# Kernel optimization log

Hardware: AMD Instinct MI355X
Metric: run time of the kernel (lower is better)

Reference implementation:

```python
import jax, jax.numpy as jnp
from jax import lax

D_MODEL = 1024
BATCH = 8
SEQ = 2048
DEPTH = 1
DEC_BATCH = 32
DEC_SEQ = 1
PAST_LEN = 16384

HEAD_DIM = 64
ATTN_GROUPS = ((128, 1), (512, 4), (2048, 16))
N_GROUPS = 3
HG = 4
N_ATTN_HEADS = N_GROUPS * HG
ATTN_WIDTH = N_ATTN_HEADS * HEAD_DIM
ATTN_OUT_WIDTH = HG * HEAD_DIM
BAND = 128
RWKV_N = 64
RWKV_WIDTH = D_MODEL // 2
RWKV_HEADS = RWKV_WIDTH // RWKV_N
DECAY_LORA = 64
AAA_LORA = 64
GATE_LORA = 128
SHIFT_WIDTH = 3 * RWKV_WIDTH + DECAY_LORA + AAA_LORA + GATE_LORA
D_FF = 4 * D_MODEL
IN_WIDTH = 3 * ATTN_WIDTH + SHIFT_WIDTH + 2 * D_MODEL
NORM_EPS = 1e-6
GN_EPS = 64e-5
NEG_INF = -1e30


def rms_norm(x, g):
    xf = x.astype(jnp.float32)
    y = xf * lax.rsqrt(jnp.mean(xf * xf, axis=-1, keepdims=True) + NORM_EPS)
    return (y * g.astype(jnp.float32)).astype(x.dtype)


def alibi_slopes():
    h = jnp.arange(1, N_ATTN_HEADS + 1, dtype=jnp.float32)
    return jnp.exp2(-8.0 * h / N_ATTN_HEADS)


def dilated_attn_prompt(q, k, v, dil, slopes):
    B, S, H, Dh = q.shape
    f32 = jnp.float32
    span = dil * BAND
    Sp = -(-S // span) * span
    L = Sp // dil
    nb = L // BAND

    def to_blocks(t):
        t = jnp.pad(t.astype(f32), ((0, 0), (0, Sp - S), (0, 0), (0, 0)))
        t = t.reshape(B, L, dil, H, Dh).transpose(0, 2, 1, 3, 4)
        return t.reshape(B, dil, nb, BAND, H, Dh)

    def with_prev(t):
        prev = jnp.concatenate([jnp.zeros_like(t[:, :, :1]), t[:, :, :-1]], axis=2)
        return jnp.concatenate([prev, t], axis=3)

    qb, kb, vb = to_blocks(q), to_blocks(k), to_blocks(v)
    k2, v2 = with_prev(kb), with_prev(vb)
    s = jnp.einsum('brnqhd,brnkhd->brnhqk', qb, k2) * (HEAD_DIM ** -0.5)
    qi = jnp.arange(BAND)[:, None]
    kj = jnp.arange(2 * BAND)[None, :]
    delta = BAND + qi - kj
    band = (delta >= 0) & (delta <= BAND)
    valid = band[None] & ((jnp.arange(nb)[:, None, None] > 0) | (kj[None] >= BAND))
    bias = -slopes[:, None, None] * (delta * dil).astype(f32)[None]
    s = jnp.where(valid[None, None, :, None], s + bias, NEG_INF)
    lse = jax.nn.logsumexp(s, axis=-1)
    p = jnp.exp(s - lse[..., None])
    o = jnp.einsum('brnhqk,brnkhd->brnqhd', p, v2)
    o = o.reshape(B, dil, L, H, Dh).transpose(0, 2, 1, 3, 4).reshape(B, Sp, H, Dh)[:, :S]
    lse = lse.transpose(0, 1, 2, 4, 3).reshape(B, dil, L, H).transpose(0, 2, 1, 3).reshape(B, Sp, H)[:, :S]
    return o, lse


def dilated_attn_sample(q, k_new, v_new, kv_buf, dil, slopes):
    B, T, H, Dh = q.shape
    f32 = jnp.float32
    Lb = kv_buf.shape[1]
    k_all = jnp.concatenate([kv_buf[:, :, 0].astype(f32), k_new.astype(f32)], axis=1)
    v_all = jnp.concatenate([kv_buf[:, :, 1].astype(f32), v_new.astype(f32)], axis=1)
    m = jnp.arange(BAND + 1)
    idx = Lb + jnp.arange(T)[:, None] - dil * m[None, :]
    valid = idx >= 0
    idx = jnp.maximum(idx, 0)
    kg = k_all[:, idx]
    vg = v_all[:, idx]
    s = jnp.einsum('bthd,btmhd->bthm', q.astype(f32), kg) * (HEAD_DIM ** -0.5)
    s = s - slopes[None, None, :, None] * (m * dil).astype(f32)[None, None, None, :]
    s = jnp.where(valid[None, :, None, :], s, NEG_INF)
    lse = jax.nn.logsumexp(s, axis=-1)
    p = jnp.exp(s - lse[..., None])
    o = jnp.einsum('bthm,btmhd->bthd', p, vg)
    return o, lse


def wkv_scan(r, decay, k, v, a_vec, b_vec, S0):
    def step(S, inp):
        r_t, w_t, k_t, v_t, a_t, b_t = inp
        sa = jnp.einsum('bhvk,bhk->bhv', S, a_t)
        S = S * w_t[:, :, None, :] + sa[..., None] * b_t[:, :, None, :] + v_t[..., None] * k_t[:, :, None, :]
        y = jnp.einsum('bhvk,bhk->bhv', S, r_t)
        return S, y
    xs = tuple(t.transpose(1, 0, 2, 3) for t in (r, decay, k, v, a_vec, b_vec))
    S, ys = lax.scan(step, S0.astype(jnp.float32), xs)
    return ys.transpose(1, 0, 2, 3), S


def rwkv_mix(zb, S0, w):
    B, T, _ = zb.shape
    H, N, R = RWKV_HEADS, RWKV_N, RWKV_WIDTH
    zf = zb.astype(jnp.float32)
    r, k, v, zw, za, zg = jnp.split(zf, [R, 2 * R, 3 * R, 3 * R + DECAY_LORA, 3 * R + DECAY_LORA + AAA_LORA], axis=-1)
    w_log = -jax.nn.softplus(-(w['w0'] + jnp.tanh(zw) @ w['w_lora_up'])) - 0.5
    decay = jnp.exp(-jnp.exp(w_log))
    a = jax.nn.sigmoid(w['a0'] + za @ w['a_lora_up'])
    g = jax.nn.sigmoid(zg) @ w['g_lora_up']
    kk = (k * w['k_k']).reshape(B, T, H, N)
    kk = kk / jnp.maximum(jnp.sqrt(jnp.sum(kk * kk, axis=-1, keepdims=True)), 1e-12)
    k = k * (1.0 + (a - 1.0) * w['k_a'])
    hd = lambda t: t.reshape(B, T, H, N)
    r_h, k_h, v_h, a_h, d_h = hd(r), hd(k), hd(v), hd(a), hd(decay)
    y, S = wkv_scan(r_h, d_h, k_h, v_h, -kk, kk * a_h, S0)
    mu = jnp.mean(y, axis=-1, keepdims=True)
    var = jnp.mean(jnp.square(y - mu), axis=-1, keepdims=True)
    yn = ((y - mu) * lax.rsqrt(var + GN_EPS)).reshape(B, T, R) * w['gn_g'] + w['gn_b']
    bonus = (jnp.sum(r_h * k_h * w['r_k'], axis=-1, keepdims=True) * v_h).reshape(B, T, R)
    return ((yn + bonus) * g).astype(zb.dtype), S


def block(x, kv_bufs, S0, shift_prev, w):
    B, T, _ = x.shape
    h = rms_norm(x, w['norm1_g'])
    z = h @ w['w_in']
    za, zb, zg = jnp.split(z, [3 * ATTN_WIDTH, 3 * ATTN_WIDTH + SHIFT_WIDTH], axis=-1)
    q, k, v = [t.reshape(B, T, N_ATTN_HEADS, HEAD_DIM) for t in jnp.split(za, 3, axis=-1)]
    slopes = alibi_slopes()
    outs, lses, kv_new = [], [], []
    for gi, (win, dil) in enumerate(ATTN_GROUPS):
        sl = slice(gi * HG, (gi + 1) * HG)
        qg, kg, vg = q[:, :, sl], k[:, :, sl], v[:, :, sl]
        if kv_bufs is None:
            o, l = dilated_attn_prompt(qg, kg, vg, dil, slopes[sl])
            rows = min(win, T)
            kv_new.append(jnp.stack([kg[:, T - rows:], vg[:, T - rows:]], axis=2))
        else:
            o, l = dilated_attn_sample(qg, kg, vg, kv_bufs[gi], dil, slopes[sl])
            kv_new.append(jnp.stack([kg, vg], axis=2))
        outs.append(o)
        lses.append(l)
    wts = jax.nn.softmax(jnp.stack(lses), axis=0)
    attn = jnp.sum(wts[..., None] * jnp.stack(outs), axis=0).reshape(B, T, ATTN_OUT_WIDTH).astype(x.dtype)
    z_prev = jnp.concatenate([shift_prev[:, None].astype(zb.dtype), zb[:, :-1]], axis=1)
    zb_mix = zb + (z_prev - zb) * w['mu_shift']
    rwkv, S = rwkv_mix(zb_mix, S0, w)
    gate = jax.nn.sigmoid((zg + w['b_gate']).astype(jnp.float32))
    gate_a, gate_b = gate[..., :D_MODEL], gate[..., D_MODEL:]
    merged = gate_a * (attn @ w['w_proj_a']) + gate_b * (rwkv @ w['w_proj_b'])
    x = x + merged.astype(x.dtype) @ w['w_out']
    hm = rms_norm(x, w['norm2_g'])
    x = x + jnp.square(jax.nn.relu(hm @ w['w_up'])) @ w['w_down']
    return x, kv_new[0], kv_new[1], kv_new[2], S, zb[:, -1]


def setup_inputs(seed: int = 0) -> dict:
    key = jax.random.key(seed)
    ks = list(jax.random.split(key, 40))
    f32 = jnp.float32

    def nrm(i, shape, scale):
        return scale * jax.random.normal(ks[i], shape, f32)

    def unif(i, shape, lo, hi):
        return jax.random.uniform(ks[i], shape, f32, lo, hi)

    Dd = DEPTH
    buf = lambda win: min(win, PAST_LEN)
    return {
        "x_prompt": nrm(0, (BATCH, SEQ, D_MODEL), 1.0),
        "x_sample": nrm(1, (DEC_BATCH, DEC_SEQ, D_MODEL), 1.0),
        "cache_kv_w128": nrm(2, (Dd, DEC_BATCH, buf(128), 2, HG, HEAD_DIM), 1.0),
        "cache_kv_w512": nrm(3, (Dd, DEC_BATCH, buf(512), 2, HG, HEAD_DIM), 1.0),
        "cache_kv_w2048": nrm(4, (Dd, DEC_BATCH, buf(2048), 2, HG, HEAD_DIM), 1.0),
        "state_wkv": nrm(5, (Dd, DEC_BATCH, RWKV_HEADS, RWKV_N, RWKV_N), 0.3),
        "state_shift": nrm(6, (Dd, DEC_BATCH, SHIFT_WIDTH), 1.0),
        "norm1_g": 1.0 + nrm(7, (Dd, D_MODEL), 0.05),
        "w_in": nrm(8, (Dd, D_MODEL, IN_WIDTH), D_MODEL ** -0.5),
        "b_gate": nrm(9, (Dd, 2 * D_MODEL), 0.1),
        "mu_shift": unif(10, (Dd, SHIFT_WIDTH), 0.0, 1.0),
        "w0": unif(11, (Dd, RWKV_WIDTH), -6.0, -0.5),
        "w_lora_up": nrm(12, (Dd, DECAY_LORA, RWKV_WIDTH), DECAY_LORA ** -0.5),
        "a0": nrm(13, (Dd, RWKV_WIDTH), 0.5),
        "a_lora_up": nrm(14, (Dd, AAA_LORA, RWKV_WIDTH), AAA_LORA ** -0.5),
        "g_lora_up": nrm(15, (Dd, GATE_LORA, RWKV_WIDTH), GATE_LORA ** -0.5),
        "k_k": 0.85 + nrm(16, (Dd, RWKV_WIDTH), 0.05),
        "k_a": 1.0 + nrm(17, (Dd, RWKV_WIDTH), 0.05),
        "r_k": nrm(18, (Dd, RWKV_HEADS, RWKV_N), 0.3),
        "gn_g": 1.0 + nrm(19, (Dd, RWKV_WIDTH), 0.05),
        "gn_b": nrm(20, (Dd, RWKV_WIDTH), 0.02),
        "w_proj_a": nrm(21, (Dd, ATTN_OUT_WIDTH, D_MODEL), ATTN_OUT_WIDTH ** -0.5),
        "w_proj_b": nrm(22, (Dd, RWKV_WIDTH, D_MODEL), RWKV_WIDTH ** -0.5),
        "w_out": nrm(23, (Dd, D_MODEL, D_MODEL), D_MODEL ** -0.5),
        "norm2_g": 1.0 + nrm(24, (Dd, D_MODEL), 0.05),
        "w_up": nrm(25, (Dd, D_MODEL, D_FF), D_MODEL ** -0.5),
        "w_down": nrm(26, (Dd, D_FF, D_MODEL), D_FF ** -0.5),
        "normf_g": 1.0 + nrm(27, (D_MODEL,), 0.05),
    }


def reference(x_prompt, x_sample, cache_kv_w128, cache_kv_w512, cache_kv_w2048, state_wkv, state_shift,
              norm1_g, w_in, b_gate, mu_shift, w0, w_lora_up, a0, a_lora_up, g_lora_up, k_k, k_a, r_k,
              gn_g, gn_b, w_proj_a, w_proj_b, w_out, norm2_g, w_up, w_down, normf_g):
    B = x_prompt.shape[0]
    xp, xs = x_prompt, x_sample
    per_p, per_s = [], []
    for l in range(DEPTH):
        w = dict(norm1_g=norm1_g[l], w_in=w_in[l], b_gate=b_gate[l], mu_shift=mu_shift[l], w0=w0[l],
                 w_lora_up=w_lora_up[l], a0=a0[l], a_lora_up=a_lora_up[l], g_lora_up=g_lora_up[l],
                 k_k=k_k[l], k_a=k_a[l], r_k=r_k[l], gn_g=gn_g[l], gn_b=gn_b[l], w_proj_a=w_proj_a[l],
                 w_proj_b=w_proj_b[l], w_out=w_out[l], norm2_g=norm2_g[l], w_up=w_up[l], w_down=w_down[l])
        S0p = jnp.zeros((B, RWKV_HEADS, RWKV_N, RWKV_N), jnp.float32)
        sh0p = jnp.zeros((B, SHIFT_WIDTH), xp.dtype)
        out_p = block(xp, None, S0p, sh0p, w)
        xp = out_p[0]
        per_p.append(out_p[1:])
        out_s = block(xs, (cache_kv_w128[l], cache_kv_w512[l], cache_kv_w2048[l]), state_wkv[l], state_shift[l], w)
        xs = out_s[0]
        per_s.append(out_s[1:])
    y_prompt = rms_norm(xp, normf_g)
    y_sample = rms_norm(xs, normf_g)
    kv128_p = jnp.stack([e[0] for e in per_p])
    kv512_p = jnp.stack([e[1] for e in per_p])
    kv2048_p = jnp.stack([e[2] for e in per_p])
    wkv_p = jnp.stack([e[3] for e in per_p])
    shift_p = jnp.stack([e[4] for e in per_p])
# ... rest of the reference not shown
```

## Files before the change

### kernel.hip

```cpp
#include <hip/hip_runtime.h>
#include <hip/hip_cooperative_groups.h>
#include <cstdio>
#include <cstdint>
namespace cg = cooperative_groups;
namespace pg8 {
#define PG8_LAS __attribute__((address_space(3)))
typedef unsigned short bf16_t;
typedef short bf16x8 __attribute__((ext_vector_type(8)));
typedef float f32x4 __attribute__((ext_vector_type(4)));
typedef unsigned u32x4 __attribute__((ext_vector_type(4)));
constexpr int BM = 256, BK = 64, HALF = 128, HTB = HALF * BK * 2  , STAGE_BYTES = 8 * HTB, NXCD = 8, WGM = 8;

__host__ __device__ __forceinline__ int lds_byte(int r, int c) { const int st = (r >> 4) * 2 + (c >> 5), rr = r & 15, cc = c & 31, ob = rr * 64 + cc * 2; return st * 1024 + (ob ^ (((ob >> 9) & 1) << 5)); }
__host__ __device__ __forceinline__ void stage_rc(int b, int& R, int& C) { const int st = b / 1024, sb = b % 1024, swz = sb ^ (((sb >> 9) & 1) << 5); R = (st >> 1) * 16 + swz / 64; C = (st & 1) * 32 + (swz % 64) / 2; }
__host__ __device__ __forceinline__ int perm32(int rho) { const int n = rho >> 4, i = rho & 15; return 8 * (i >> 2) + 4 * n + (i & 3); }

struct Unit { int pm, pn; };
struct Gemm { const bf16_t* A; const bf16_t* Bt; int M, N, K; };

struct StaticOrder {
    int nM, nN, nwg, G, c;
    __host__ __device__ void init(int M, int N, int G_, int c_) { nM = M / BM; nN = N / BM; nwg = nM * nN; G = G_; c = c_; }
    __host__ __device__ bool next(int i, Unit& u) const {
        const long L = (long)i * G + c; if (L >= nwg) return false;
// ... 573 lines not shown
    LAS float* pw = lg + 128; LAS float* pa = pw + 64; LAS float* pg = pa + 64;
    LAS float* sR = pg + 64; LAS float* sW = sR + 64; LAS float* sK = sW + 64; LAS float* sV = sK + 64; LAS float* sA = sV + 64; LAS float* sB = sA + 64; LAS float* sG = sB + 64; LAS float* sY = sG + 64; LAS float* sC = sY + 64;
    const float* zb = ZS + (size_t)b * NIN_ + QKVW; const float* pv = state_shift + (size_t)b * ZBW;
    if (tid < 448) { int col; if (tid < 192) col = (tid >> 6) * 512 + h * 64 + (tid & 63); else col = 1536 + (tid - 192);
        const float cur = zb[col], prv = pv[col]; const float mx = cur + (prv - cur) * w.mu[col];
        if (tid < 64) xr[tid] = mx; else if (tid < 128) xk[tid - 64] = mx; else if (tid < 192) xv[tid - 128] = mx; else if (tid < 256) lw[tid - 192] = tanhf(mx); else if (tid < 320) la[tid - 256] = mx; else lg[tid - 320] = sigm(mx); }
    __syncthreads();
    if (tid < 192) { const int which = tid >> 6, nn = tid & 63, c = h * 64 + nn; float acc = 0.f;
        if (which == 0) {
#pragma unroll 16
            for (int j = 0; j < 64; ++j) acc += lw[j] * w.wl[j * 512 + c]; pw[nn] = acc; }
        else if (which == 1) {
#pragma unroll 16
            for (int j = 0; j < 64; ++j) acc += la[j] * w.al[j * 512 + c]; pa[nn] = acc; }
        else {
#pragma unroll 16
            for (int j = 0; j < 128; ++j) acc += lg[j] * w.gl[j * 512 + c]; pg[nn] = acc; } }
    __syncthreads();
    if (wid == 0) { const int c = h * 64 + lane; const float r = xr[lane], k = xk[lane], v = xv[lane];
        const float dec = decay_of(w.w0[c], pw[lane]); const float a = sigm(w.a0[c] + pa[lane]);
        const float kkr = k * w.k_k[c]; const float nrm = fmaxf(sqrtf(wave_sum(kkr * kkr)), 1e-12f); const float kk = kkr / nrm;
        const float kp = k * (1.f + (a - 1.f) * w.k_a[c]); const float cs = wave_sum(r * kp * w.r_k[c]);
        sR[lane] = r; sW[lane] = dec; sK[lane] = kp; sV[lane] = v; sA[lane] = -kk; sB[lane] = kk * a; sG[lane] = pg[lane]; if (lane == 0) sC[0] = cs; }
    __syncthreads();
    { const int row = tid >> 3, kq = tid & 7; const float* S0 = state_wkv + ((size_t)(b * 8 + h) * 64 + row) * 64 + 8 * kq; float s[8];
      const f32x4 s0 = *(const f32x4*)S0, s1 = *(const f32x4*)(S0 + 4); s[0] = s0[0]; s[1] = s0[1]; s[2] = s0[2]; s[3] = s0[3]; s[4] = s1[0]; s[5] = s1[1]; s[6] = s1[2]; s[7] = s1[3];
      float dot = 0.f;
#pragma unroll
      for (int i = 0; i < 8; ++i) dot += s[i] * sA[8 * kq + i];
      const float sa = red8(dot); const float vv = sV[row]; float yp = 0.f;
#pragma unroll
      for (int i = 0; i < 8; ++i) { s[i] = s[i] * sW[8 * kq + i] + sa * sB[8 * kq + i] + vv * sK[8 * kq + i]; yp += s[i] * sR[8 * kq + i]; }
      const float y = red8(yp); float* So = out + O_WKVS + ((size_t)(b * 8 + h) * 64 + row) * 64 + 8 * kq;
      *(f32x4*)So = (f32x4){s[0], s[1], s[2], s[3]}; *(f32x4*)(So + 4) = (f32x4){s[4], s[5], s[6], s[7]};
      if (kq == 0) sY[row] = y; }
    __syncthreads();
    if (wid == 0) { const int c = h * 64 + lane; const float y = sY[lane]; const float mu = wave_sum(y) * (1.f / 64.f); const float dv = y - mu; const float var = wave_sum(dv * dv) * (1.f / 64.f);
        const float yn = dv * rsqrtf(var + GN_EPS) * w.gn_g[c] + w.gn_b[c]; RWS[(size_t)b * 512 + c] = (bf16_t)f2bf((yn + sC[0] * sV[lane]) * sG[lane]); }
    __syncthreads();
}

constexpr int RC_P = 0, RC_P2 = 2048, RC_Q = 4096, RC_Q2 = 5120, RC_BK = 6144, RC_VT = 10240, RC_DC = 12288, RC_BYTES = 12544;
constexpr int PS = 68;
constexpr int PR_XR = 0, PR_XK = 8704, PR_XV = 17408, PR_PW = 26112, PR_PA = 34816, PR_PG = 43520, PR_LW = 52224, PR_LA = 56832, PR_LG = 61440, PR_GM = 70144, PR_TM = 80384, PR_PP = 82944, PR_QQ = 91648;
struct PrepLd { u32x2 c[7], p[7]; };
__device__ __forceinline__ f32x4 ub4(u32x2 w) { f32x4 r; r[0] = __builtin_bit_cast(float, w.x << 16); r[1] = __builtin_bit_cast(float, w.x & 0xffff0000u); r[2] = __builtin_bit_cast(float, w.y << 16); r[3] = __builtin_bit_cast(float, w.y & 0xffff0000u); return r; }
__device__ __forceinline__ void prep_load(PrepLd& ld, int item, const bf16_t* ZB) {
    const int tid = threadIdx.x, tt = tid >> 4, q = tid & 15; const int bh = item >> 6, c32 = item & 63, b = bh >> 3, h = bh & 7, t = c32 * 32 + tt, c0 = h * 64 + 4 * q;
    const bf16_t* cur = ZB + ((size_t)b * T_ + t) * ZBW; const bf16_t* prv = cur - ZBW; const bool hp = t > 0; const u32x2 z = (u32x2){0u, 0u};
    ld.c[0] = *(const u32x2*)(cur + c0); ld.c[1] = *(const u32x2*)(cur + 512 + c0); ld.c[2] = *(const u32x2*)(cur + 1024 + c0); ld.c[3] = *(const u32x2*)(cur + 1536 + 4 * q); ld.c[4] = *(const u32x2*)(cur + 1600 + 4 * q); ld.c[5] = *(const u32x2*)(cur + 1664 + 8 * q); ld.c[6] = *(const u32x2*)(cur + 1668 + 8 * q);
    ld.p[0] = hp ? *(const u32x2*)(prv + c0) : z; ld.p[1] = hp ? *(const u32x2*)(prv + 512 + c0) : z; ld.p[2] = hp ? *(const u32x2*)(prv + 1024 + c0) : z; ld.p[3] = hp ? *(const u32x2*)(prv + 1536 + 4 * q) : z; ld.p[4] = hp ? *(const u32x2*)(prv + 1600 + 4 * q) : z;
    ld.p[5] = hp ? *(const u32x2*)(prv + 1664 + 8 * q) : z; ld.p[6] = hp ? *(const u32x2*)(prv + 1668 + 8 * q) : z;
}
__device__ __forceinline__ void prep_item(LAS unsigned char* lds, int item, int next_item, PrepLd& ld, const bf16_t* ZB, const RwW w, const bf16_t* WlT, const bf16_t* AlT, const bf16_t* GlT, float* G, float* BON, unsigned char* REC) {
    int tid_ = threadIdx.x; asm volatile("" : "+v"(tid_));
    const int tid = tid_, wid = __builtin_amdgcn_readfirstlane(tid >> 6), lane = tid & 63, fr = lane & 15, fq = lane >> 4;
    const int bh = item >> 6, c32 = item & 63, b = bh >> 3, h = bh & 7, t0 = c32 * 32;
    LAS float* XR = (LAS float*)(lds + PR_XR); LAS float* XK = (LAS float*)(lds + PR_XK); LAS float* XV = (LAS float*)(lds + PR_XV);
    LAS float* PW = (LAS float*)(lds + PR_PW); LAS float* PA = (LAS float*)(lds + PR_PA); LAS float* PG = (LAS float*)(lds + PR_PG);
    LAS unsigned char* LW = lds + PR_LW; LAS unsigned char* LA = lds + PR_LA; LAS unsigned char* LG = lds + PR_LG;
    LAS float* GM = (LAS float*)(lds + PR_GM); LAS float* TM = (LAS float*)(lds + PR_TM); LAS float* PP = (LAS float*)(lds + PR_PP); LAS float* QQ = (LAS float*)(lds + PR_QQ);
    const int ttile = wid >> 2, ntile = wid & 3; const int ncol = h * 64 + ntile * 16 + fr;
    const int tt = tid >> 4, q = tid & 15, c0 = h * 64 + 4 * q;
    { const f32x4 mu_r = *(const f32x4*)(w.mu + c0), mu_k = *(const f32x4*)(w.mu + 512 + c0), mu_v = *(const f32x4*)(w.mu + 1024 + c0);
      const f32x4 mu_w = *(const f32x4*)(w.mu + 1536 + 4 * q), mu_a = *(const f32x4*)(w.mu + 1600 + 4 * q), mu_g0 = *(const f32x4*)(w.mu + 1664 + 8 * q), mu_g1 = *(const f32x4*)(w.mu + 1668 + 8 * q);
      f32x4 cr = ub4(ld.c[0]), ck = ub4(ld.c[1]), cv = ub4(ld.c[2]), cw = ub4(ld.c[3]), ca = ub4(ld.c[4]), cg0 = ub4(ld.c[5]), cg1 = ub4(ld.c[6]);
      const f32x4 pr = ub4(ld.p[0]), pk = ub4(ld.p[1]), pv = ub4(ld.p[2]), pw = ub4(ld.p[3]), pa = ub4(ld.p[4]), pg0 = ub4(ld.p[5]), pg1 = ub4(ld.p[6]);
      cr = cr + (pr - cr) * mu_r; ck = ck + (pk - ck) * mu_k; cv = cv + (pv - cv) * mu_v; cw = cw + (pw - cw) * mu_w; ca = ca + (pa - ca) * mu_a; cg0 = cg0 + (pg0 - cg0) * mu_g0; cg1 = cg1 + (pg1 - cg1) * mu_g1;
      *(LAS f32x4*)(XR + tt * PS + 4 * q) = cr; *(LAS f32x4*)(XK + tt * PS + 4 * q) = ck; *(LAS f32x4*)(XV + tt * PS + 4 * q) = cv;
      u32x2 o; o.x = pk2(tanh_fast(cw[0]), tanh_fast(cw[1])); o.y = pk2(tanh_fast(cw[2]), tanh_fast(cw[3])); *(LAS u32x2*)(LW + tt * 144 + 8 * q) = o;
      o.x = pk2(ca[0], ca[1]); o.y = pk2(ca[2], ca[3]); *(LAS u32x2*)(LA + tt * 144 + 8 * q) = o;
      u32x4 o4; o4.x = pk2(sigm(cg0[0]), sigm(cg0[1])); o4.y = pk2(sigm(cg0[2]), sigm(cg0[3])); o4.z = pk2(sigm(cg1[0]), sigm(cg1[1])); o4.w = pk2(sigm(cg1[2]), sigm(cg1[3])); *(LAS u32x4*)(LG + tt * 272 + 16 * q) = o4; }
    __syncthreads();
    if (next_item >= 0) prep_load(ld, next_item, ZB);
    { f32x4 wl = (f32x4){0.f, 0.f, 0.f, 0.f}, al = wl, gl = wl;
#pragma unroll
      for (int ks = 0; ks < 2; ++ks) { const bf16x8 aw = *(const LAS bf16x8*)(LW + (ttile * 16 + fr) * 144 + 64 * ks + 16 * fq), aa = *(const LAS bf16x8*)(LA + (ttile * 16 + fr) * 144 + 64 * ks + 16 * fq);
          const bf16x8 bw = *(const bf16x8*)(WlT + (size_t)ncol * 64 + 32 * ks + 8 * fq), ba = *(const bf16x8*)(AlT + (size_t)ncol * 64 + 32 * ks + 8 * fq);
          wl = __builtin_amdgcn_mfma_f32_16x16x32_bf16(aw, bw, wl, 0, 0, 0); al = __builtin_amdgcn_mfma_f32_16x16x32_bf16(aa, ba, al, 0, 0, 0); }
#pragma unroll
      for (int ks = 0; ks < 4; ++ks) { const bf16x8 ag = *(const LAS bf16x8*)(LG + (ttile * 16 + fr) * 272 + 64 * ks + 16 * fq); const bf16x8 bg = *(const bf16x8*)(GlT + (size_t)ncol * 128 + 32 * ks + 8 * fq);
          gl = __builtin_amdgcn_mfma_f32_16x16x32_bf16(ag, bg, gl, 0, 0, 0); }
#pragma unroll
      for (int e = 0; e < 4; ++e) { const int tr = ttile * 16 + 4 * fq + e, nc = ntile * 16 + fr; PW[tr * PS + nc] = wl[e]; PA[tr * PS + nc] = al[e]; PG[tr * PS + nc] = gl[e]; } }
    __syncthreads();
    { const f32x4 c_w0 = *(const f32x4*)(w.w0 + c0), c_a0 = *(const f32x4*)(w.a0 + c0), c_kk = *(const f32x4*)(w.k_k + c0), c_ka = *(const f32x4*)(w.k_a + c0), c_rk = *(const f32x4*)(w.r_k + c0);
      const f32x4 wl = *(LAS f32x4*)(PW + tt * PS + 4 * q), al = *(LAS f32x4*)(PA + tt * PS + 4 * q), gl = *(LAS f32x4*)(PG + tt * PS + 4 * q);
      const f32x4 r4 = *(LAS f32x4*)(XR + tt * PS + 4 * q), k4 = *(LAS f32x4*)(XK + tt * PS + 4 * q), v4 = *(LAS f32x4*)(XV + tt * PS + 4 * q);
      f32x4 dec, a4, kkr, kp; float ssq = 0.f, cs = 0.f;
#pragma unroll
      for (int e = 0; e < 4; ++e) { dec[e] = decay_of(c_w0[e], wl[e]); a4[e] = sigm(c_a0[e] + al[e]); kkr[e] = k4[e] * c_kk[e]; ssq += kkr[e] * kkr[e]; kp[e] = k4[e] * (1.f + (a4[e] - 1.f) * c_ka[e]); cs += r4[e] * kp[e] * c_rk[e]; }
      ssq = red16(ssq); cs = red16(cs); const float inv = 1.f / fmaxf(sqrtf(ssq), 1e-12f);
      const f32x4 kk = kkr * inv;
      *(LAS f32x4*)(PW + tt * PS + 4 * q) = dec; *(LAS f32x4*)(PA + tt * PS + 4 * q) = -kk; *(LAS f32x4*)(PG + tt * PS + 4 * q) = kk * a4; *(LAS f32x4*)(XK + tt * PS + 4 * q) = kp;
      const size_t off = ((size_t)b * T_ + t0 + tt) * 512 + c0; *(f32x4*)(G + off) = gl; *(f32x4*)(BON + off) = v4 * cs; }
    __syncthreads();
    unsigned char* rec0 = REC + (size_t)(bh * 128 + c32 * 2) * RC_BYTES;
    { const int s1 = wid >> 2, arr = wid & 3, k = lane; float Dc = 1.f; LAS float* dst = arr == 0 ? PA : (arr == 1 ? PG : (arr == 2 ? XK : XR));
      float wv[16], xv[16];
#pragma unroll
      for (int t = 0; t < 16; ++t) { const int o = (s1 * 16 + t) * PS + k; wv[t] = PW[o]; xv[t] = dst[o]; }
#pragma unroll
      for (int t = 0; t < 16; ++t) { const int o = (s1 * 16 + t) * PS + k; const float Dp = Dc; Dc *= wv[t];
          float f; if (arr == 0) f = Dp; else if (arr == 3) f = Dc; else f = __builtin_amdgcn_rcpf(Dc);
          dst[o] = xv[t] * f; }
      if (arr == 0) *(float*)(rec0 + (size_t)s1 * RC_BYTES + RC_DC + 4 * k) = Dc; }
    __syncthreads();
    const int s = wid >> 2;
    unsigned char* rec = rec0 + (size_t)s * RC_BYTES;
    { const int which = wid & 3; const LAS float* X = (which < 2) ? PA : XR; const LAS float* Yv = (which & 1) ? XK : PG;
      f32x4 acc = (f32x4){0.f, 0.f, 0.f, 0.f};
#pragma unroll
      for (int m = 0; m < 4; ++m) { const f32x4 xa = *(const LAS f32x4*)(X + (s * 16 + fr) * PS + 16 * m + 4 * fq), yb = *(const LAS f32x4*)(Yv + (s * 16 + fr) * PS + 16 * m + 4 * fq);
#pragma unroll
          for (int j = 0; j < 4; ++j) acc = __builtin_amdgcn_mfma_f32_16x16x4f32(xa[j], yb[j], acc, 0, 0, 0); }
#pragma unroll
      for (int e = 0; e < 4; ++e) { const int t = 4 * fq + e; const bool keep = (which < 2) ? (fr < t) : (fr <= t); GM[((s * 4 + which) * 16 + t) * 20 + fr] = keep ? acc[e] : 0.f; } }
    __syncthreads();
    if (tid >= 256) { const int u = tid - 256; const int ss = u >> 7, k = (u >> 1) & 63, half = u & 1; const LAS float* src = half ? XK : PG; unsigned char* rr = rec0 + (size_t)ss * RC_BYTES + RC_BK + k * 64;
#pragma unroll
        for (int c = 0; c < 2; ++c) { u32x4 o; const LAS float* p = src + (ss * 16 + 8 * c) * PS + k;
            o.x = pk2(p[0], p[PS]); o.y = pk2(p[2 * PS], p[3 * PS]); o.z = pk2(p[4 * PS], p[5 * PS]); o.w = pk2(p[6 * PS], p[7 * PS]);
            *(u32x4*)(rr + (((half * 2 + c) ^ ((k >> 2) & 3)) << 4)) = o; } }
    else if (tid >= 128) { const int ss = (tid - 128) >> 6, v = tid & 63; unsigned char* rr = rec0 + (size_t)ss * RC_BYTES + RC_VT + v * 32;
#pragma unroll
        for (int c = 0; c < 2; ++c) { u32x4 o; const LAS float* p = XV + (ss * 16 + 8 * c) * PS + v;
            o.x = pk2(p[0], p[PS]); o.y = pk2(p[2 * PS], p[3 * PS]); o.z = pk2(p[4 * PS], p[5 * PS]); o.w = pk2(p[6 * PS], p[7 * PS]);
            *(u32x4*)(rr + c * 16) = o; } }
    if (wid == 0 && lane < 32) { const int ss = lane >> 4, j = lane & 15; float x[16];
#pragma unroll
        for (int t = 0; t < 16; ++t) { float sum = (t == j) ? 1.f : 0.f; const LAS float* Lr = GM + ((ss * 4 + 0) * 16 + t) * 20;
#pragma unroll
            for (int i = 0; i < t; ++i) sum += Lr[i] * x[i];
            x[t] = sum; TM[(ss * 16 + t) * 20 + j] = sum;
            if ((t & 3) == 3) asm volatile("" ::: "memory"); } }
    __syncthreads();
    { const f32x4 ta = *(const LAS f32x4*)(TM + (s * 16 + fr) * 20 + 4 * fq); f32x4 acc = (f32x4){0.f, 0.f, 0.f, 0.f};
#pragma unroll
      for (int j = 0; j < 4; ++j) acc = __builtin_amdgcn_mfma_f32_16x16x4f32(ta[j], PA[(s * 16 + 4 * fq + j) * PS + ntile * 16 + fr], acc, 0, 0, 0);
#pragma unroll
      for (int e = 0; e < 4; ++e) { const int t = 4 * fq + e, k = ntile * 16 + fr; PP[(s * 16 + t) * PS + k] = acc[e];
          *(bf16_t*)(rec + RC_P + t * 128 + ((((k >> 3) ^ ((t >> 1) & 7))) << 4) + (k & 7) * 2) = (bf16_t)f2bf(acc[e]); }
      if (ntile == 0) { f32x4 aq = (f32x4){0.f, 0.f, 0.f, 0.f};
#pragma unroll
          for (int j = 0; j < 4; ++j) aq = __builtin_amdgcn_mfma_f32_16x16x4f32(ta[j], GM[((s * 4 + 1) * 16 + 4 * fq + j) * 20 + fr], aq, 0, 0, 0);
#pragma unroll
          for (int e = 0; e < 4; ++e) { const int t = 4 * fq + e; QQ[(s * 16 + t) * 20 + fr] = aq[e];
              *(bf16_t*)(rec + RC_Q + t * 64 + ((((fr >> 3)) ^ ((t >> 2) & 3)) << 4) + (fr & 7) * 2) = (bf16_t)f2bf(aq[e]);
// ... 56 lines not shown
    st[0] = st[0] * o.DC0; st[1] = st[1] * o.DC1; st[2] = st[2] * o.DC2; st[3] = st[3] * o.DC3;
}
__device__ __forceinline__ void seq_warm(int bh, int wv, const unsigned char* REC, volatile LAS int* prog) {
    const int lane = threadIdx.x & 63; const unsigned char* rec = REC + (size_t)bh * 128 * RC_BYTES;
    for (int c = wv; c < 128; c += 4) {
        for (int spin = 0; spin < 4096 && *prog + 10 < c; ++spin) __builtin_amdgcn_s_sleep(8);
        const unsigned char* p = rec + (size_t)c * RC_BYTES + lane * 64; unsigned acc = 0u;
#pragma unroll
        for (int i = 0; i < 3; ++i) { const unsigned v = *(const volatile unsigned*)(p + i * 4096); acc += v; }
        if (lane < 4) { const unsigned v = *(const volatile unsigned*)(p + 3 * 4096); acc += v; }
        asm volatile("" :: "v"(acc));
    }
}
__device__ __forceinline__ void seq_unit(LAS unsigned char* lds, int bh, int wv, const unsigned char* REC, float* Y, float* out, volatile LAS int* prog) {
    const int lane = threadIdx.x & 63, fr = lane & 15, fq = lane >> 4, v0 = wv * 16, b = bh >> 3, h = bh & 7;
    LAS unsigned char* Shi = lds + wv * 5376; LAS unsigned char* Slo = Shi + 2304; LAS unsigned char* Ul = Slo + 2304;
    f32x4 st[4];
#pragma unroll
    for (int i = 0; i < 4; ++i) st[i] = (f32x4){0.f, 0.f, 0.f, 0.f};
    const unsigned char* rec = REC + (size_t)bh * 128 * RC_BYTES;
    float* ybase = Y + (size_t)b * T_ * 512 + h * 64 + v0 + fr;
    Ops A, B; load_ops(A, rec, fr, fq, v0);
    for (int c = 0; c < 128; c += 2) {
        load_ops(B, rec + (size_t)(c + 1) * RC_BYTES, fr, fq, v0);
        seq_step(A, st, Shi, Slo, Ul, fr, fq, ybase + (size_t)(c * 16) * 512);
        if (c + 2 < 128) load_ops(A, rec + (size_t)(c + 2) * RC_BYTES, fr, fq, v0);
        seq_step(B, st, Shi, Slo, Ul, fr, fq, ybase + (size_t)((c + 1) * 16) * 512);
        if (wv == 0 && lane == 0) *prog = c + 2;
    }
    if (wv == 0 && lane == 0) *prog = 1000;
#pragma unroll
    for (int mt = 0; mt < 4; ++mt) *(f32x4*)(out + O_WKVP + ((size_t)(b * 8 + h) * 64 + v0 + fr) * 64 + 16 * mt + 4 * fq) = st[mt];
}

struct Args { const float* in[28]; float* out; unsigned char* ws; int ph_lo, ph_hi; };
constexpr int N_PH = 10;

__global__ void __launch_bounds__(512, 2) fwd_kernel(Args args) {
    extern __shared__ __attribute__((aligned(16))) unsigned char lds_raw[];
    LAS unsigned char* lds = (LAS unsigned char*)lds_raw;
    const int tid = threadIdx.x, lane = tid & 63, wid = __builtin_amdgcn_readfirstlane(tid >> 6);
    const int G = gridDim.x, bx = blockIdx.x;
    const int gw = bx * 8 + wid, NGW = G * 8;
    unsigned char* ws = args.ws; float* out = args.out;
    const float* x = args.in[0]; const float* xs = args.in[1];
    unsigned* ctl = (unsigned*)(ws + WS_CTL);
    float* SS1 = (float*)(ws + CTL_SS1); float* SS1S = (float*)(ws + CTL_SS1S); float* SS2 = (float*)(ws + CTL_SS2); float* SS2S = (float*)(ws + CTL_SS2S);
    bf16_t* WinT = (bf16_t*)(ws + WS_WIN); bf16_t* WaT = (bf16_t*)(ws + WS_WA); bf16_t* WbT = (bf16_t*)(ws + WS_WB); bf16_t* WoT = (bf16_t*)(ws + WS_WO); bf16_t* WupT = (bf16_t*)(ws + WS_WUP); bf16_t* WdnT = (bf16_t*)(ws + WS_WDN);
    bf16_t* WlT = (bf16_t*)(ws + WS_WL); bf16_t* AlT = (bf16_t*)(ws + WS_AL); bf16_t* GlT = (bf16_t*)(ws + WS_GL);
    unsigned char* sm = ws + WS_SMALL;
    bf16_t* H1S = (bf16_t*)(sm + SM_H1S); float* ZS = (float*)(sm + SM_ZS); bf16_t* ATTS = (bf16_t*)(sm + SM_ATTS); bf16_t* RWS = (bf16_t*)(sm + SM_RWS); bf16_t* MGS = (bf16_t*)(sm + SM_MGS); bf16_t* X1GS = (bf16_t*)(sm + SM_X1GS); bf16_t* US = (bf16_t*)(sm + SM_US);
    bf16_t* H1 = (bf16_t*)(ws + WS_H1); bf16_t* QKV = (bf16_t*)(ws + WS_QKV); bf16_t* ZB = (bf16_t*)(ws + WS_ZB); bf16_t* U = (bf16_t*)(ws + WS_U); bf16_t* GATE = (bf16_t*)(ws + WS_GATE);
    bf16_t* OG = (bf16_t*)(ws + WS_OG); float* LSE = (float*)(ws + WS_LSE); bf16_t* ATT = (bf16_t*)(ws + WS_ATT); bf16_t* RW = (bf16_t*)(ws + WS_RW); bf16_t* MG = (bf16_t*)(ws + WS_MG);
    float* Yb = (float*)(ws + WS_Y); float* Gb = (float*)(ws + WS_G); float* BON = (float*)(ws + WS_BON); float* TMP = (float*)(ws + WS_TMP);
    SP sp; sp.ZS = ZS; sp.b_gate = args.in[9]; sp.out = out; sp.xs = xs; sp.g2 = args.in[24]; sp.MGS = MGS; sp.X1GS = X1GS; sp.US = US; sp.SS1S = SS1S; sp.SS2S = SS2S;
    const int lo = args.ph_lo, hi = args.ph_hi;
    if (tid < 32) ((volatile LAS unsigned*)(lds + MISC_OFF))[tid] = 0u;
    __syncthreads();
    if (lo < 0) cg::this_grid().sync();
    XcdBarrier xbar = xcd_barrier_post((unsigned*)(ws + CTL_BAR), (volatile LAS unsigned*)(lds + MISC_OFF) + 8);
#ifndef MK_ONLY
#define MK_ONLY -1
#endif
#define IN(k) ((MK_ONLY < 0 || MK_ONLY == (k)) && lo <= (k) && (k) < hi)
#define SEAM(k) do { if (IN(k) && IN((k) + 1)) { xcd_barrier(xbar); } } while (0)

    if (IN(0)) {
        LAS float* scr = (LAS float*)(lds + wid * 16384);
        constexpr int I_IN = 16 * 192, I_A = 4 * 32, I_B = 8 * 32, I_O = 16 * 32, I_UP = 16 * 128, I_DN = 64 * 32, I_WL = 16, I_AL = 16, I_GL = 32;
        constexpr int NITEMS = I_IN + I_A + I_B + I_O + I_UP + I_DN + I_WL + I_AL + I_GL;
        for (int it = gw; it < NITEMS; it += NGW) {
            int r = it;
            if (r < I_IN) { p0_transpose_item(args.in[8], 1024, 6144, WinT, scr, r, lane); continue; } r -= I_IN;
            if (r < I_A) { p0_transpose_item(args.in[21], 256, 1024, WaT, scr, r, lane); continue; } r -= I_A;
            if (r < I_B) { p0_transpose_item(args.in[22], 512, 1024, WbT, scr, r, lane); continue; } r -= I_B;
            if (r < I_O) { p0_transpose_item(args.in[23], 1024, 1024, WoT, scr, r, lane); continue; } r -= I_O;
            if (r < I_UP) { p0_transpose_item(args.in[25], 1024, 4096, WupT, scr, r, lane); continue; } r -= I_UP;
            if (r < I_DN) { p0_transpose_item(args.in[26], 4096, 1024, WdnT, scr, r, lane); continue; } r -= I_DN;
            if (r < I_WL) { p0_transpose_item(args.in[12], 64, 512, WlT, scr, r, lane); continue; } r -= I_WL;
            if (r < I_AL) { p0_transpose_item(args.in[14], 64, 512, AlT, scr, r, lane); continue; } r -= I_AL;
            p0_transpose_item(args.in[15], 128, 512, GlT, scr, r, lane);
        }
        for (int m0 = gw * 2; m0 < M_ + MS_; m0 += NGW * 2) {
            const float* xr0 = (m0 < M_) ? (x + (size_t)m0 * D_) : (xs + (size_t)(m0 - M_) * D_); const float* xr1 = (m0 + 1 < M_) ? (x + (size_t)(m0 + 1) * D_) : (xs + (size_t)(m0 + 1 - M_) * D_);
            bf16_t* o0 = (m0 < M_) ? (H1 + (size_t)m0 * D_) : (H1S + (size_t)(m0 - M_) * D_); bf16_t* o1 = (m0 + 1 < M_) ? (H1 + (size_t)(m0 + 1) * D_) : (H1S + (size_t)(m0 + 1 - M_) * D_);
            rms_row2_to_bf16(xr0, xr1, args.in[7], o0, o1, lane); }
        __syncthreads();
    }
    SEAM(0);
    if (IN(1)) {
        pg8::Gemm g{H1, WinT, M_, NIN_, D_}; pg8::StaticOrder S; S.init(M_, NIN_, G, bx);
        EpiZ E{QKV, ZB, GATE, args.in[9], out};
        pg8::gemm_phase<EpiZ, pg8::StaticOrder, true, true>(lds, g, S, E);
        sample_gemm<0>(lds, H1S, D_, WinT, nullptr, 0, nullptr, NIN_, sp);
    }
    SEAM(1);
    RwW w; w.mu = args.in[10]; w.w0 = args.in[11]; w.wl = args.in[12]; w.a0 = args.in[13]; w.al = args.in[14]; w.gl = args.in[15]; w.k_k = args.in[16]; w.k_a = args.in[17]; w.r_k = args.in[18]; w.gn_g = args.in[19]; w.gn_b = args.in[20];
    unsigned char* REC = ws + WS_REC;
    if (IN(2)) {
        for (int rep = 0; rep < PROBE_PREP; ++rep)
        { PrepLd ld; prep_load(ld, bx, ZB);
          for (int it = bx; it < 4096; it += G) prep_item(lds, it, (it + G < 4096) ? it + G : -1, ld, ZB, w, WlT, AlT, GlT, Gb, BON, REC); }
    }
    SEAM(2);
    if (IN(3)) {
        for (int rep = 0; rep < PROBE_SEQ; ++rep)
        { volatile LAS int* prog = (volatile LAS int*)(lds + MISC_OFF) + 4;
          if (tid == 0) *prog = 0;
          __syncthreads();
          if (bx < 64 && wid < 4) seq_unit(lds, bx, wid, REC, Yb, out, prog); }
        __syncthreads();
        volatile LAS int* qslot = (volatile LAS int*)(lds + MISC_OFF);
        for (;;) {
            if (tid == 0) *qslot = (int)atomicAdd(ctl, 1u);
            __syncthreads(); const int item = *qslot; __syncthreads();
            if (item >= 288 * PROBE_ATTN) break;
            if ((item % 288) < 32) sample_attn(lds, item % 288, ZS, args.in[2], args.in[3], args.in[4], ATTS);
            else sample_rwkv(lds, (item % 288) - 32, ZS, args.in[5], args.in[6], w, out, RWS);
        }
        {
            constexpr int NA = 1536 * PROBE_ATTN;
            if (tid == 0) { qslot[0] = (int)atomicAdd(ctl + 1, 1u); qslot[1] = (int)atomicAdd(ctl + 1, 1u); }
            __syncthreads(); int cur = qslot[0], nxt = qslot[1]; __syncthreads();
            AttnLd L;
            if (cur < NA) attn_load(L, cur % 1536, QKV);
            while (cur < NA) {
                int tk = 0; if (tid == 0) tk = (int)atomicAdd(ctl + 1, 1u);
                attn_unit(lds, cur % 1536, (nxt < NA) ? (nxt % 1536) : -1, L, QKV, OG, LSE, qslot, tk);
                const int nn = *qslot;
                cur = nxt; nxt = nn;
            }
        }
    }
    SEAM(3);
    if (IN(4)) {
        const float* gn_g = args.in[19]; const float* gn_b = args.in[20];
        for (int m0 = gw * 2; m0 < M_; m0 += NGW * 2) {
            f32x4 o0[2], o1[2], o2[2], y0[2], y1[2], bo0[2], bo1[2], gg0[2], gg1[2]; float l0[2], l1[2], l2[2];
            const int hs = lane >> 4;
#pragma unroll
            for (int u = 0; u < 2; ++u) { const size_t m = (size_t)(m0 + u); l0[u] = LSE[m * 12 + hs]; l1[u] = LSE[m * 12 + 4 + hs]; l2[u] = LSE[m * 12 + 8 + hs];
                o0[u] = load4bf(OG + m * 768 + 4 * lane); o1[u] = load4bf(OG + m * 768 + 256 + 4 * lane); o2[u] = load4bf(OG + m * 768 + 512 + 4 * lane);
                const size_t off = m * 512 + 8 * lane; y0[u] = *(const f32x4*)(Yb + off); y1[u] = *(const f32x4*)(Yb + off + 4); bo0[u] = *(const f32x4*)(BON + off); bo1[u] = *(const f32x4*)(BON + off + 4); gg0[u] = *(const f32x4*)(Gb + off); gg1[u] = *(const f32x4*)(Gb + off + 4); }
            const f32x4 g0 = *(const f32x4*)(gn_g + 8 * lane), g1 = *(const f32x4*)(gn_g + 8 * lane + 4), b0 = *(const f32x4*)(gn_b + 8 * lane), b1 = *(const f32x4*)(gn_b + 8 * lane + 4);
#pragma unroll
            for (int u = 0; u < 2; ++u) { const size_t m = (size_t)(m0 + u);
                const float mm = fmaxf(l0[u], fmaxf(l1[u], l2[u])); const float w0 = __expf(l0[u] - mm), w1 = __expf(l1[u] - mm), w2 = __expf(l2[u] - mm); const float inv = 1.f / (w0 + w1 + w2);
                store4bf(ATT + m * 256 + 4 * lane, (o0[u] * w0 + o1[u] * w1 + o2[u] * w2) * inv);
                const float mu = red8((y0[u][0] + y0[u][1]) + (y0[u][2] + y0[u][3]) + (y1[u][0] + y1[u][1]) + (y1[u][2] + y1[u][3])) * (1.f / 64.f); const f32x4 d0 = y0[u] - mu, d1 = y1[u] - mu;
                const float var = red8((d0[0] * d0[0] + d0[1] * d0[1]) + (d0[2] * d0[2] + d0[3] * d0[3]) + (d1[0] * d1[0] + d1[1] * d1[1]) + (d1[2] * d1[2] + d1[3] * d1[3])) * (1.f / 64.f); const float rstd = rsqrtf(var + GN_EPS);
                store8bf(RW + m * 512 + 8 * lane, (d0 * rstd * g0 + b0 + bo0[u]) * gg0[u], (d1 * rstd * g1 + b1 + bo1[u]) * gg1[u]); }
        }
    }
    SEAM(4);
    if (IN(5)) {
        pg8::StaticOrder S; S.init(M_, D_, G, bx);
        int ka = 256, kb = 512; asm volatile("" : "+s"(ka), "+s"(kb));
        { pg8::Gemm g{ATT, WaT, M_, D_, ka}; EpiPA E{GATE, TMP}; pg8::gemm_phase<EpiPA, pg8::StaticOrder, true, true>(lds, g, S, E); }
        { pg8::Gemm g{RW, WbT, M_, D_, kb}; EpiPB E{GATE, TMP, MG}; pg8::gemm_phase<EpiPB, pg8::StaticOrder, true, true>(lds, g, S, E); }
        sample_gemm<1>(lds, ATTS, 256, WaT, RWS, 512, WbT, D_, sp);
    }
    SEAM(5);
    if (IN(6)) {
        pg8::Gemm g{MG, WoT, M_, D_, D_}; pg8::StaticOrder S; S.init(M_, D_, G, bx);
        EpiRes<true> E{x, out + O_Y, H1, args.in[24], SS1};
        pg8::gemm_phase<EpiRes<true>, pg8::StaticOrder, true, true>(lds, g, S, E);
        sample_gemm<2>(lds, MGS, D_, WoT, nullptr, 0, nullptr, D_, sp);
    }
    SEAM(6);
    if (IN(7)) {
        pg8::Gemm g{H1, WupT, M_, FF_, D_}; pg8::StaticOrder S; S.init(M_, FF_, G, bx);
        EpiUp E{SS1, U};
        pg8::gemm_phase<EpiUp, pg8::StaticOrder, true, true>(lds, g, S, E);
        sample_gemm<3>(lds, X1GS, D_, WupT, nullptr, 0, nullptr, FF_, sp);
    }
    SEAM(7);
    if (IN(8)) {
        pg8::Gemm g{U, WdnT, M_, D_, FF_}; pg8::StaticOrder S; S.init(M_, D_, G, bx);
        EpiRes<false> E{out + O_Y, out + O_Y, nullptr, nullptr, SS2};
        pg8::gemm_phase<EpiRes<false>, pg8::StaticOrder, true, true>(lds, g, S, E);
        sample_gemm<4>(lds, US, FF_, WdnT, nullptr, 0, nullptr, D_, sp);
    }
    SEAM(8);
    if (IN(9)) {
        const float* gf = args.in[27];
        for (int m0 = gw * 4; m0 < M_ + MS_; m0 += NGW * 4) {
            float* rowp[4]; float rs[4]; f32x4 v[4][4];
#pragma unroll
            for (int u = 0; u < 4; ++u) { const int m = m0 + u; rowp[u] = (m < M_) ? (out + O_Y + (size_t)m * D_) : (out + O_YS + (size_t)(m - M_) * D_); const float ss = (m < M_) ? SS2[m] : SS2S[m - M_]; rs[u] = rsqrtf(ss * (1.f / D_) + NORM_EPS); }
#pragma unroll
            for (int u = 0; u < 4; ++u)
#pragma unroll
                for (int j = 0; j < 4; ++j) v[u][j] = *((const f32x4*)rowp[u] + lane + 64 * j);
#pragma unroll
            for (int j = 0; j < 4; ++j) { const f32x4 gg = *((const f32x4*)gf + lane + 64 * j);
#pragma unroll
// ... 37 lines not shown
```

Before: 1.043 ms.

## Hoist per-head LoRA weights into registers and store gate/bonus buffers as bf16

Prep work is re-partitioned so each block always handles the same RWKV head, which lets it load that head's decay/a/gate LoRA weight fragments into registers once instead of per item. The intermediate gate and bonus buffers are stored in bf16 instead of fp32, halving their write and read traffic. This risks small precision loss. Prep work now runs only when the grid size is a multiple of 8.

```diff
diff --git a/kernel.hip b/kernel.hip
--- a/kernel.hip
+++ b/kernel.hip
@@ -649,7 +649,7 @@
     ld.p[0] = hp ? *(const u32x2*)(prv + c0) : z; ld.p[1] = hp ? *(const u32x2*)(prv + 512 + c0) : z; ld.p[2] = hp ? *(const u32x2*)(prv + 1024 + c0) : z; ld.p[3] = hp ? *(const u32x2*)(prv + 1536 + 4 * q) : z; ld.p[4] = hp ? *(const u32x2*)(prv + 1600 + 4 * q) : z;
     ld.p[5] = hp ? *(const u32x2*)(prv + 1664 + 8 * q) : z; ld.p[6] = hp ? *(const u32x2*)(prv + 1668 + 8 * q) : z;
 }
-__device__ __forceinline__ void prep_item(LAS unsigned char* lds, int item, int next_item, PrepLd& ld, const bf16_t* ZB, const RwW w, const bf16_t* WlT, const bf16_t* AlT, const bf16_t* GlT, float* G, float* BON, unsigned char* REC) {
+__device__ __forceinline__ void prep_item(LAS unsigned char* lds, int item, int next_item, PrepLd& ld, const bf16_t* ZB, const RwW w, const bf16x8 (&Bw)[2], const bf16x8 (&Ba)[2], const bf16x8 (&Bg)[4], bf16_t* G, bf16_t* BON, unsigned char* REC) {
     int tid_ = threadIdx.x; asm volatile("" : "+v"(tid_));
     const int tid = tid_, wid = __builtin_amdgcn_readfirstlane(tid >> 6), lane = tid & 63, fr = lane & 15, fq = lane >> 4;
     const int bh = item >> 6, c32 = item & 63, b = bh >> 3, h = bh & 7, t0 = c32 * 32;
@@ -657,7 +657,7 @@
     LAS float* PW = (LAS float*)(lds + PR_PW); LAS float* PA = (LAS float*)(lds + PR_PA); LAS float* PG = (LAS float*)(lds + PR_PG);
     LAS unsigned char* LW = lds + PR_LW; LAS unsigned char* LA = lds + PR_LA; LAS unsigned char* LG = lds + PR_LG;
     LAS float* GM = (LAS float*)(lds + PR_GM); LAS float* TM = (LAS float*)(lds + PR_TM); LAS float* PP = (LAS float*)(lds + PR_PP); LAS float* QQ = (LAS float*)(lds + PR_QQ);
-    const int ttile = wid >> 2, ntile = wid & 3; const int ncol = h * 64 + ntile * 16 + fr;
+    const int ttile = wid >> 2, ntile = wid & 3;
     const int tt = tid >> 4, q = tid & 15, c0 = h * 64 + 4 * q;
     { const f32x4 mu_r = *(const f32x4*)(w.mu + c0), mu_k = *(const f32x4*)(w.mu + 512 + c0), mu_v = *(const f32x4*)(w.mu + 1024 + c0);
       const f32x4 mu_w = *(const f32x4*)(w.mu + 1536 + 4 * q), mu_a = *(const f32x4*)(w.mu + 1600 + 4 * q), mu_g0 = *(const f32x4*)(w.mu + 1664 + 8 * q), mu_g1 = *(const f32x4*)(w.mu + 1668 + 8 * q);
@@ -673,11 +673,10 @@
     { f32x4 wl = (f32x4){0.f, 0.f, 0.f, 0.f}, al = wl, gl = wl;
 #pragma unroll
       for (int ks = 0; ks < 2; ++ks) { const bf16x8 aw = *(const LAS bf16x8*)(LW + (ttile * 16 + fr) * 144 + 64 * ks + 16 * fq), aa = *(const LAS bf16x8*)(LA + (ttile * 16 + fr) * 144 + 64 * ks + 16 * fq);
-          const bf16x8 bw = *(const bf16x8*)(WlT + (size_t)ncol * 64 + 32 * ks + 8 * fq), ba = *(const bf16x8*)(AlT + (size_t)ncol * 64 + 32 * ks + 8 * fq);
-          wl = __builtin_amdgcn_mfma_f32_16x16x32_bf16(aw, bw, wl, 0, 0, 0); al = __builtin_amdgcn_mfma_f32_16x16x32_bf16(aa, ba, al, 0, 0, 0); }
-#pragma unroll
-      for (int ks = 0; ks < 4; ++ks) { const bf16x8 ag = *(const LAS bf16x8*)(LG + (ttile * 16 + fr) * 272 + 64 * ks + 16 * fq); const bf16x8 bg = *(const bf16x8*)(GlT + (size_t)ncol * 128 + 32 * ks + 8 * fq);
-          gl = __builtin_amdgcn_mfma_f32_16x16x32_bf16(ag, bg, gl, 0, 0, 0); }
+          wl = __builtin_amdgcn_mfma_f32_16x16x32_bf16(aw, Bw[ks], wl, 0, 0, 0); al = __builtin_amdgcn_mfma_f32_16x16x32_bf16(aa, Ba[ks], al, 0, 0, 0); }
+#pragma unroll
+      for (int ks = 0; ks < 4; ++ks) { const bf16x8 ag = *(const LAS bf16x8*)(LG + (ttile * 16 + fr) * 272 + 64 * ks + 16 * fq);
+          gl = __builtin_amdgcn_mfma_f32_16x16x32_bf16(ag, Bg[ks], gl, 0, 0, 0); }
 #pragma unroll
       for (int e = 0; e < 4; ++e) { const int tr = ttile * 16 + 4 * fq + e, nc = ntile * 16 + fr; PW[tr * PS + nc] = wl[e]; PA[tr * PS + nc] = al[e]; PG[tr * PS + nc] = gl[e]; } }
     __syncthreads();
@@ -690,7 +689,7 @@
       ssq = red16(ssq); cs = red16(cs); const float inv = 1.f / fmaxf(sqrtf(ssq), 1e-12f);
       const f32x4 kk = kkr * inv;
       *(LAS f32x4*)(PW + tt * PS + 4 * q) = dec; *(LAS f32x4*)(PA + tt * PS + 4 * q) = -kk; *(LAS f32x4*)(PG + tt * PS + 4 * q) = kk * a4; *(LAS f32x4*)(XK + tt * PS + 4 * q) = kp;
-      const size_t off = ((size_t)b * T_ + t0 + tt) * 512 + c0; *(f32x4*)(G + off) = gl; *(f32x4*)(BON + off) = v4 * cs; }
+      const size_t off = ((size_t)b * T_ + t0 + tt) * 512 + c0; store4bf(G + off, gl); store4bf(BON + off, v4 * cs); }
     __syncthreads();
     unsigned char* rec0 = REC + (size_t)(bh * 128 + c32 * 2) * RC_BYTES;
     { const int s1 = wid >> 2, arr = wid & 3, k = lane; float Dc = 1.f; LAS float* dst = arr == 0 ? PA : (arr == 1 ? PG : (arr == 2 ? XK : XR));
@@ -853,7 +852,7 @@
     bf16_t* H1S = (bf16_t*)(sm + SM_H1S); float* ZS = (float*)(sm + SM_ZS); bf16_t* ATTS = (bf16_t*)(sm + SM_ATTS); bf16_t* RWS = (bf16_t*)(sm + SM_RWS); bf16_t* MGS = (bf16_t*)(sm + SM_MGS); bf16_t* X1GS = (bf16_t*)(sm + SM_X1GS); bf16_t* US = (bf16_t*)(sm + SM_US);
     bf16_t* H1 = (bf16_t*)(ws + WS_H1); bf16_t* QKV = (bf16_t*)(ws + WS_QKV); bf16_t* ZB = (bf16_t*)(ws + WS_ZB); bf16_t* U = (bf16_t*)(ws + WS_U); bf16_t* GATE = (bf16_t*)(ws + WS_GATE);
     bf16_t* OG = (bf16_t*)(ws + WS_OG); float* LSE = (float*)(ws + WS_LSE); bf16_t* ATT = (bf16_t*)(ws + WS_ATT); bf16_t* RW = (bf16_t*)(ws + WS_RW); bf16_t* MG = (bf16_t*)(ws + WS_MG);
-    float* Yb = (float*)(ws + WS_Y); float* Gb = (float*)(ws + WS_G); float* BON = (float*)(ws + WS_BON); float* TMP = (float*)(ws + WS_TMP);
+    float* Yb = (float*)(ws + WS_Y); bf16_t* Gb = (bf16_t*)(ws + WS_G); bf16_t* BON = (bf16_t*)(ws + WS_BON); float* TMP = (float*)(ws + WS_TMP);
     SP sp; sp.ZS = ZS; sp.b_gate = args.in[9]; sp.out = out; sp.xs = xs; sp.g2 = args.in[24]; sp.MGS = MGS; sp.X1GS = X1GS; sp.US = US; sp.SS1S = SS1S; sp.SS2S = SS2S;
     const int lo = args.ph_lo, hi = args.ph_hi;
     if (tid < 32) ((volatile LAS unsigned*)(lds + MISC_OFF))[tid] = 0u;
@@ -900,8 +899,18 @@
     unsigned char* REC = ws + WS_REC;
     if (IN(2)) {
         for (int rep = 0; rep < PROBE_PREP; ++rep)
-        { PrepLd ld; prep_load(ld, bx, ZB);
-          for (int it = bx; it < 4096; it += G) prep_item(lds, it, (it + G < 4096) ? it + G : -1, ld, ZB, w, WlT, AlT, GlT, Gb, BON, REC); }
+        if ((G & 7) == 0) {
+            const int h = bx & 7, j0 = bx >> 3; const int fr_ = lane & 15, fq_ = lane >> 4, ncol = h * 64 + (wid & 3) * 16 + fr_;
+            bf16x8 Bw[2], Ba[2], Bg[4];
+#pragma unroll
+            for (int ks = 0; ks < 2; ++ks) { Bw[ks] = *(const bf16x8*)(WlT + (size_t)ncol * 64 + 32 * ks + 8 * fq_); Ba[ks] = *(const bf16x8*)(AlT + (size_t)ncol * 64 + 32 * ks + 8 * fq_); }
+#pragma unroll
+            for (int ks = 0; ks < 4; ++ks) Bg[ks] = *(const bf16x8*)(GlT + (size_t)ncol * 128 + 32 * ks + 8 * fq_);
+            const int jstep = G >> 3;
+            PrepLd ld; if (j0 < 512) prep_load(ld, (((j0 >> 6) * 8 + h) << 6) | (j0 & 63), ZB);
+            for (int j = j0; j < 512; j += jstep) { const int jn = j + jstep; const int it = (((j >> 6) * 8 + h) << 6) | (j & 63); const int nx = (jn < 512) ? ((((jn >> 6) * 8 + h) << 6) | (jn & 63)) : -1;
+                prep_item(lds, it, nx, ld, ZB, w, Bw, Ba, Bg, Gb, BON, REC); }
+        }
     }
     SEAM(2);
     if (IN(3)) {
@@ -942,7 +951,7 @@
 #pragma unroll
             for (int u = 0; u < 2; ++u) { const size_t m = (size_t)(m0 + u); l0[u] = LSE[m * 12 + hs]; l1[u] = LSE[m * 12 + 4 + hs]; l2[u] = LSE[m * 12 + 8 + hs];
                 o0[u] = load4bf(OG + m * 768 + 4 * lane); o1[u] = load4bf(OG + m * 768 + 256 + 4 * lane); o2[u] = load4bf(OG + m * 768 + 512 + 4 * lane);
-                const size_t off = m * 512 + 8 * lane; y0[u] = *(const f32x4*)(Yb + off); y1[u] = *(const f32x4*)(Yb + off + 4); bo0[u] = *(const f32x4*)(BON + off); bo1[u] = *(const f32x4*)(BON + off + 4); gg0[u] = *(const f32x4*)(Gb + off); gg1[u] = *(const f32x4*)(Gb + off + 4); }
+                const size_t off = m * 512 + 8 * lane; y0[u] = *(const f32x4*)(Yb + off); y1[u] = *(const f32x4*)(Yb + off + 4); bo0[u] = load4bf(BON + off); bo1[u] = load4bf(BON + off + 4); gg0[u] = load4bf(Gb + off); gg1[u] = load4bf(Gb + off + 4); }
             const f32x4 g0 = *(const f32x4*)(gn_g + 8 * lane), g1 = *(const f32x4*)(gn_g + 8 * lane + 4), b0 = *(const f32x4*)(gn_b + 8 * lane), b1 = *(const f32x4*)(gn_b + 8 * lane + 4);
 #pragma unroll
             for (int u = 0; u < 2; ++u) { const size_t m = (size_t)(m0 + u);
```

Result: faster. 1.002 ms (-4.0%).
